# Kernel tuning notes

Measured on AMD Instinct MI355X. Metric: run time of the kernel, lower is better.

The kernel has to match this reference:

```python
"""Hybrid bidirectional encoder trunk (Hymba-style parallel head groups).

Each layer:
  h   = RMSNorm_pre(x)
  p   = h @ w_in                      # single combined input projection, columns split among groups
  yc  = short gated conv mixer on p[..., :3*D_CONV]   (8 heads x 64 channels)
  yf  = Re(2-D DFT over (positions, 64 group channels)) on p[..., 3*D_CONV:]  (8 channel groups x 64)
  m   = concat(HeadRMSNorm(yc), HeadRMSNorm(yf)) @ w_out
  x   = x + RMSNorm_post(m)
  f   = relu(RMSNorm_pre2(x) @ w_up)^2 @ w_down
  x   = x + RMSNorm_post2(f)

Inputs:  x_prompt (BATCH, SEQ, D_MODEL), x_sample (DEC_BATCH, DEC_SEQ, D_MODEL), per-layer weights stacked on a leading DEPTH axis.
Outputs: (y_prompt (BATCH, SEQ, D_MODEL), y_sample (DEC_BATCH, DEC_SEQ, D_MODEL)).
"""
import jax, jax.numpy as jnp
from jax import lax

D_MODEL = 1024
BATCH = 2
SEQ = 16384
DEPTH = 4
DEC_BATCH = 8
DEC_SEQ = 8192

D_MIX = D_MODEL
HEAD_DIM = 64
D_CONV = D_MIX // 2
D_FOURIER = D_MIX - D_CONV
N_CONV_HEADS = D_CONV // HEAD_DIM
N_FOURIER_GROUPS = D_FOURIER // HEAD_DIM
CONV_WIDTH = 3
D_FF = 4 * D_MODEL
D_IN_PROJ = 3 * D_CONV + D_FOURIER
EPS = 1e-6


def rms_norm(x, g):
    xf = x.astype(jnp.float32)
    y = xf * lax.rsqrt(jnp.mean(xf * xf, axis=-1, keepdims=True) + EPS)
    return (y * g.astype(jnp.float32)).astype(x.dtype)


def head_rms_norm(u, g, n_heads):
    b, s, d = u.shape
    uf = u.astype(jnp.float32).reshape(b, s, n_heads, d // n_heads)
    uf = uf * lax.rsqrt(jnp.mean(uf * uf, axis=-1, keepdims=True) + EPS)
    return (uf.reshape(b, s, d) * g.astype(jnp.float32)).astype(u.dtype)


def short_conv_mixer(u, conv_w):
    gate_b, gate_c, v = jnp.split(u, 3, axis=-1)
    z = gate_c * v
    zp = jnp.pad(z, ((0, 0), (1, 1), (0, 0)))
    conv = zp[:, :-2] * conv_w[0] + zp[:, 1:-1] * conv_w[1] + zp[:, 2:] * conv_w[2]
    return gate_b * conv


def fourier_mixer(u):
    b, s, d = u.shape
    ug = u.astype(jnp.float32).reshape(b, s, N_FOURIER_GROUPS, HEAD_DIM)
    yg = jnp.fft.fftn(ug, axes=(1, 3), norm="ortho").real
    return yg.reshape(b, s, d).astype(u.dtype)


def encoder_layer(x, g_mix_pre, w_in, conv_w, g_conv_out, g_fourier_out, w_out,
                  g_mix_post, g_mlp_pre, w_up, w_down, g_mlp_post):
    h = rms_norm(x, g_mix_pre)
    p = jnp.einsum("bsd,de->bse", h, w_in)
    yc = short_conv_mixer(p[..., :3 * D_CONV], conv_w)
    yf = fourier_mixer(p[..., 3 * D_CONV:])
    merged = jnp.concatenate(
        [head_rms_norm(yc, g_conv_out, N_CONV_HEADS),
         head_rms_norm(yf, g_fourier_out, N_FOURIER_GROUPS)], axis=-1)
    m = jnp.einsum("bse,ed->bsd", merged, w_out)
    x = x + rms_norm(m, g_mix_post)
    h2 = rms_norm(x, g_mlp_pre)
    a = jax.nn.relu(jnp.einsum("bsd,df->bsf", h2, w_up))
    f = jnp.einsum("bsf,fd->bsd", a * a, w_down)
    return x + rms_norm(f, g_mlp_post)


def run_trunk(x, g_mix_pre, w_in, conv_w, g_conv_out, g_fourier_out, w_out,
              g_mix_post, g_mlp_pre, w_up, w_down, g_mlp_post):
    for l in range(DEPTH):
        x = encoder_layer(x, g_mix_pre[l], w_in[l], conv_w[l], g_conv_out[l],
                          g_fourier_out[l], w_out[l], g_mix_post[l], g_mlp_pre[l],
                          w_up[l], w_down[l], g_mlp_post[l])
    return x


def setup_inputs(seed: int = 0) -> dict:
    key = jax.random.key(seed)
    ks = jax.random.split(key, 13)
    f32 = jnp.float32

    def gain(k, d):
        return 1.0 + 0.05 * jax.random.normal(k, (DEPTH, d), f32)

    return {
        "x_prompt": jax.random.normal(ks[0], (BATCH, SEQ, D_MODEL), f32),
        "x_sample": jax.random.normal(ks[1], (DEC_BATCH, DEC_SEQ, D_MODEL), f32),
        "g_mix_pre": gain(ks[2], D_MODEL),
        "w_in": jax.random.normal(ks[3], (DEPTH, D_MODEL, D_IN_PROJ), f32) * D_MODEL ** -0.5,
        "conv_w": jax.random.normal(ks[4], (DEPTH, CONV_WIDTH, D_CONV), f32) * CONV_WIDTH ** -0.5,
        "g_conv_out": gain(ks[5], D_CONV),
        "g_fourier_out": gain(ks[6], D_FOURIER),
        "w_out": jax.random.normal(ks[7], (DEPTH, D_MIX, D_MODEL), f32) * D_MIX ** -0.5,
        "g_mix_post": gain(ks[8], D_MODEL),
        "g_mlp_pre": gain(ks[9], D_MODEL),
        "w_up": jax.random.normal(ks[10], (DEPTH, D_MODEL, D_FF), f32) * D_MODEL ** -0.5,
        "w_down": jax.random.normal(ks[11], (DEPTH, D_FF, D_MODEL), f32) * D_FF ** -0.5,
        "g_mlp_post": gain(ks[12], D_MODEL),
    }


def reference(x_prompt, x_sample, g_mix_pre, w_in, conv_w, g_conv_out, g_fourier_out,
              w_out, g_mix_post, g_mlp_pre, w_up, w_down, g_mlp_post):
    y_prompt = run_trunk(x_prompt, g_mix_pre, w_in, conv_w, g_conv_out, g_fourier_out,
                         w_out, g_mix_post, g_mlp_pre, w_up, w_down, g_mlp_post)
    y_sample = run_trunk(x_sample, g_mix_pre, w_in, conv_w, g_conv_out, g_fourier_out,
                         w_out, g_mix_post, g_mlp_pre, w_up, w_down, g_mlp_post)
    return (y_prompt, y_sample)
```

## Files before the change

kernel.hip:

```cpp
#include <hip/hip_runtime.h>
#include <hip/hip_cooperative_groups.h>
#include <cstdio>
namespace cg = cooperative_groups;

#define LAS __attribute__((address_space(3)))
typedef unsigned short bf16_t;
typedef short bf16x8 __attribute__((ext_vector_type(8)));
typedef float f32x4 __attribute__((ext_vector_type(4)));
typedef float f32x2 __attribute__((ext_vector_type(2)));
typedef unsigned u32x4 __attribute__((ext_vector_type(4)));
typedef unsigned u32x2 __attribute__((ext_vector_type(2)));

constexpr int D = 1024, DIN = 2048, DFF = 4096, NL = 4;
constexpr int SP = 16384, BP = 2, SS = 8192, BS = 8;
constexpr int TP = BP * SP, TS = BS * SS, T = TP + TS;
constexpr float EPS = 1e-6f;
constexpr int NCH = 2;
constexpr int TCH = T / NCH;

constexpr size_t MiB = (size_t)1 << 20;
constexpr size_t WS_W = 1 * MiB;
constexpr size_t WL_IN = 0, WL_OUT = 4 * MiB, WL_UP = 6 * MiB, WL_DN = 14 * MiB, WL_SZ = 22 * MiB;
constexpr size_t WS_X = WS_W + NL * WL_SZ;
constexpr size_t WS_H = WS_X + (size_t)T * D * 2;
constexpr size_t WS_INTER = WS_H + (size_t)T * D * 2;
constexpr size_t WS_MF = WS_INTER + (size_t)T * 256 * 8;
constexpr size_t WS_RS = WS_MF + (size_t)T * D * 2;
constexpr size_t WS_END = WS_RS + 1 * MiB;

constexpr int LDS_STAGE = 131072, LDS_MISC = 139264, LDS_BYTES = LDS_MISC + 4096;
constexpr int NTHREADS = 512, NWAVES = 8;

struct Params {
    const float* xp; const float* xs; const float* g_mix_pre; const float* w_in; const float* conv_w;
    const float* g_conv_out; const float* g_fourier_out; const float* w_out; const float* g_mix_post;
    const float* g_mlp_pre; const float* w_up; const float* w_down; const float* g_mlp_post;
    float* out; unsigned char* ws;
};

__device__ __forceinline__ unsigned cvt_pk_bf16(float lo, float hi) { unsigned r; asm volatile("v_cvt_pk_bf16_f32 %0, %1, %2" : "=v"(r) : "v"(lo), "v"(hi)); return r; }
__device__ __forceinline__ float bf_lo(unsigned w) { return __uint_as_float(w << 16); }
__device__ __forceinline__ float bf_hi(unsigned w) { return __uint_as_float(w & 0xffff0000u); }
__device__ __forceinline__ float wave_sum(float v) {
#pragma unroll
    for (int o = 1; o < 64; o <<= 1) v += __shfl_xor(v, o);
    return v;
}
__device__ __forceinline__ void load8(const bf16_t* ptr, float (&v)[8]) {
    const u32x4 q = *(const u32x4*)ptr;
    v[0] = bf_lo(q.x); v[1] = bf_hi(q.x); v[2] = bf_lo(q.y); v[3] = bf_hi(q.y); v[4] = bf_lo(q.z); v[5] = bf_hi(q.z); v[6] = bf_lo(q.w); v[7] = bf_hi(q.w);
}

namespace pg8 {
constexpr int BM = 256, BK = 64, HALF = 128, HTB = HALF * BK * 2, STAGE_BYTES = 8 * HTB, NXCD = 8, WGM = 8;
__device__ __forceinline__ int lds_byte(int r, int c) { const int st = (r >> 4) * 2 + (c >> 5), rr = r & 15, cc = c & 31, ob = rr * 64 + cc * 2; return st * 1024 + (ob ^ (((ob >> 9) & 1) << 5)); }
__device__ __forceinline__ void stage_rc(int b, int& R, int& C) { const int st = b / 1024, sb = b % 1024, swz = sb ^ (((sb >> 9) & 1) << 5); R = (st >> 1) * 16 + swz / 64; C = (st & 1) * 32 + (swz % 64) / 2; }
__device__ __forceinline__ int perm32(int rho) { const int n = rho >> 4, i = rho & 15; return 8 * (i >> 2) + 4 * n + (i & 3); }

struct Unit { int pm, pn; };
struct Gemm { const bf16_t* A; const bf16_t* Bt; int M, N, K; const bf16_t* A2; int split; };

struct StaticOrder {
    int nM, nN, nwg, G, c;
    __device__ void init(int M, int N, int G_, int c_) { nM = M / BM; nN = N / BM; nwg = nM * nN; G = G_; c = c_; }
    __device__ bool next(int i, Unit& u) const {
        const long L = (long)i * G + c; if (L >= nwg) return false;
        int wgid = (int)L; { const int q = nwg / NXCD, r = nwg % NXCD, xcd = wgid % NXCD, off = wgid / NXCD; wgid = (xcd < r ? xcd * (q + 1) : r * (q + 1) + (xcd - r) * q) + off; }
        const int nig = WGM * nN, gid = wgid / nig, fm = gid * WGM, gsz = (nM - fm) < WGM ? (nM - fm) : WGM;
        u.pm = fm + ((wgid % nig) % gsz); u.pn = (wgid % nig) / gsz; return true;
    }
};

struct EpiBf16 {
    bf16_t* O; int ldc; int act; const float* rs; bf16_t* O2; int split;
    __device__ __forceinline__ void operator()(const f32x4 (&acc)[2][2][4][2], const Unit& u, int wr, int wc, int fr, int fq) const {
        const bool lo = u.pm < split; bf16_t* Ob = lo ? O : O2;
        const int grow0 = u.pm * BM + wr * 64 + fr, row0 = grow0 - (lo ? 0 : split * BM); const int col0 = u.pn * BM + wc * 32 + 8 * fq;
#pragma unroll
        for (int ai = 0; ai < 2; ++ai)
#pragma unroll
            for (int m = 0; m < 4; ++m) { bf16_t* rowp = Ob + (size_t)(row0 + ai * HALF + m * 16) * ldc + col0; const float sc = rs ? rs[grow0 + ai * HALF + m * 16] : 1.f;
#pragma unroll
                for (int bj = 0; bj < 2; ++bj) { f32x4 v0 = acc[ai][bj][m][0] * sc, v1 = acc[ai][bj][m][1] * sc;
                    if (act) {
#pragma unroll
                        for (int j = 0; j < 4; ++j) { const float a0 = fmaxf(v0[j], 0.f), a1 = fmaxf(v1[j], 0.f); v0[j] = a0 * a0; v1[j] = a1 * a1; } }
                    u32x4 w; w.x = cvt_pk_bf16(v0[0], v0[1]); w.y = cvt_pk_bf16(v0[2], v0[3]); w.z = cvt_pk_bf16(v1[0], v1[1]); w.w = cvt_pk_bf16(v1[2], v1[3]);
                    *(u32x4*)(rowp + bj * HALF) = w; } }
    }
};

template <class Epi, class Sched>
__device__ __forceinline__ void gemm_phase(LAS unsigned char* lds, const Gemm g, const Sched& S, const Epi& E) {
    int tid_ = threadIdx.x; asm volatile("" : "+v"(tid_));
    const int tid = tid_, wid = __builtin_amdgcn_readfirstlane(tid >> 6), lane = tid & 63, wr = wid >> 2, wc = wid & 3, fr = lane & 15, fq = lane >> 4;
    const int K = g.K, nt = K / BK;
    unsigned voffA[2], voffB[2];
#pragma unroll
    for (int i = 0; i < 2; ++i) { int R, C; stage_rc(tid * 16 + i * 8192, R, C); const int Rb = (R & ~31) + perm32(R & 31);
        voffA[i] = (unsigned)(R * K + C) * 2u; voffB[i] = (unsigned)(Rb * K + C) * 2u; }
    const size_t kstep = (size_t)(BK * 2);
    const size_t hstep = (size_t)HALF * K * 2;
    const size_t tstep = 2 * hstep;
    const unsigned ldsw = (unsigned)wid * 1024u;
    const int aoff = lds_byte(wr * 64 + fr, fq * 8), boff = lds_byte(wc * 32 + fr, fq * 8);
#define PG8_SA(b, h) (((b) * 2 + (h)) * HTB)
#define PG8_SB(b, h) ((4 + (b) * 2 + (h)) * HTB)
#define PG8_STAGE(bufoff, gbase, voff) do { _Pragma("unroll") for (int _i = 0; _i < 2; ++_i) \
        __builtin_amdgcn_global_load_lds((const unsigned*)((const char*)(gbase) + (voff)[_i]), (LAS unsigned*)(lds + (bufoff) + ldsw + _i * 8192), 16, 0, 0); } while (0)
#define PG8_LDA(dst, b, h) do { _Pragma("unroll") for (int m = 0; m < 4; ++m) _Pragma("unroll") for (int k = 0; k < 2; ++k) dst[m][k] = *(const LAS bf16x8*)(lds + PG8_SA(b, h) + aoff + m * 2048 + k * 1024); } while (0)
#define PG8_LDB(dst, b, h) do { _Pragma("unroll") for (int n = 0; n < 2; ++n) _Pragma("unroll") for (int k = 0; k < 2; ++k) dst[n][k] = *(const LAS bf16x8*)(lds + PG8_SB(b, h) + boff + n * 2048 + k * 1024); } while (0)
#define PG8_MMA(ai, bj, At, Bt) do { __builtin_amdgcn_s_setprio(1); _Pragma("unroll") for (int m = 0; m < 4; ++m) _Pragma("unroll") for (int n = 0; n < 2; ++n) _Pragma("unroll") for (int k = 0; k < 2; ++k) \
        acc[ai][bj][m][n] = __builtin_amdgcn_mfma_f32_16x16x32_bf16(Bt[n][k], At[m][k], acc[ai][bj][m][n], 0, 0, 0); __builtin_amdgcn_s_setprio(0); } while (0)
#define PG8_WAIT_V(n) asm volatile("s_waitcnt vmcnt(" #n ")" ::: "memory")
#define PG8_WAIT_L(n) asm volatile("s_waitcnt lgkmcnt(" #n ")" ::: "memory")
#define PG8_BAR __builtin_amdgcn_s_barrier()
#define PG8_SCHED __builtin_amdgcn_sched_barrier(0)
    Unit cur, nxt; int ui = 0;
    if (!S.next(0, cur)) return;
    f32x4 acc[2][2][4][2];
#pragma unroll
    for (int a = 0; a < 2; ++a)
#pragma unroll
        for (int b = 0; b < 2; ++b)
#pragma unroll
            for (int m = 0; m < 4; ++m)
#pragma unroll
                for (int n = 0; n < 2; ++n) acc[a][b][m][n] = (f32x4){0.f, 0.f, 0.f, 0.f};
    bf16x8 At[4][2], B0[2][2], B1[2][2];
#define PG8_APANEL(pm_) ((const char*)(((pm_) < g.split ? (unsigned long long)g.A : (unsigned long long)g.A2 - (unsigned long long)g.split * tstep) + (unsigned long long)(pm_) * tstep))
    const char* cA = PG8_APANEL(cur.pm); const char* cB = (const char*)g.Bt + (size_t)cur.pn * tstep;
    PG8_STAGE(PG8_SB(0, 0), cB, voffB); PG8_STAGE(PG8_SA(0, 0), cA, voffA); PG8_STAGE(PG8_SB(0, 1), cB + hstep, voffB); PG8_STAGE(PG8_SA(0, 1), cA + hstep, voffA);
    if (wr == 1) PG8_BAR;
    PG8_WAIT_V(4); PG8_BAR;
    PG8_STAGE(PG8_SB(1, 0), cB + kstep, voffB); PG8_STAGE(PG8_SA(1, 0), cA + kstep, voffA); PG8_STAGE(PG8_SB(1, 1), cB + hstep + kstep, voffB);
    PG8_WAIT_V(6); PG8_BAR;
    for (;;) {
        const bool has_next = S.next(ui + 1, nxt);
        const char* nA = has_next ? PG8_APANEL(nxt.pm) : cA; const char* nB = has_next ? (const char*)g.Bt + (size_t)nxt.pn * tstep : cB;
        for (int t = 0; t < nt; t += 2) {
            const bool last = (t == nt - 2);
            const char* a1 = cA + (size_t)(t + 1) * kstep;
            const char* a2 = last ? nA : cA + (size_t)(t + 2) * kstep; const char* b2 = last ? nB : cB + (size_t)(t + 2) * kstep;
            const char* a3 = a2 + kstep; const char* b3 = b2 + kstep;
            PG8_LDB(B0, 0, 0); PG8_SCHED; PG8_LDA(At, 0, 0); PG8_STAGE(PG8_SA(1, 1), a1 + hstep, voffA);
            PG8_WAIT_L(8); PG8_BAR; PG8_WAIT_L(0); PG8_MMA(0, 0, At, B0); PG8_BAR; PG8_SCHED;
            PG8_LDB(B1, 0, 1); PG8_STAGE(PG8_SB(0, 0), b2, voffB);
            PG8_BAR; PG8_WAIT_L(0); PG8_MMA(0, 1, At, B1); PG8_BAR;
            PG8_LDA(At, 0, 1); PG8_STAGE(PG8_SA(0, 0), a2, voffA);
            PG8_BAR; PG8_WAIT_L(0); PG8_MMA(1, 0, At, B0); PG8_BAR; PG8_SCHED;
            PG8_STAGE(PG8_SB(0, 1), b2 + hstep, voffB);
            PG8_WAIT_V(6); PG8_BAR; PG8_MMA(1, 1, At, B1); PG8_BAR;
            PG8_LDB(B0, 1, 0); PG8_SCHED; PG8_LDA(At, 1, 0); PG8_STAGE(PG8_SA(0, 1), a2 + hstep, voffA);
            PG8_WAIT_L(8); PG8_BAR; PG8_WAIT_L(0); PG8_MMA(0, 0, At, B0); PG8_BAR; PG8_SCHED;
            PG8_LDB(B1, 1, 1); PG8_STAGE(PG8_SB(1, 0), b3, voffB);
            PG8_BAR; PG8_WAIT_L(0); PG8_MMA(0, 1, At, B1); PG8_BAR;
            PG8_LDA(At, 1, 1); PG8_STAGE(PG8_SA(1, 0), a3, voffA);
            PG8_BAR; PG8_WAIT_L(0); PG8_MMA(1, 0, At, B0); PG8_BAR; PG8_SCHED;
            PG8_STAGE(PG8_SB(1, 1), b3 + hstep, voffB);
            PG8_WAIT_V(6); PG8_BAR; PG8_MMA(1, 1, At, B1); PG8_BAR;
        }
        E(acc, cur, wr, wc, fr, fq);
        if (!has_next) break;
#pragma unroll
        for (int a = 0; a < 2; ++a)
#pragma unroll
            for (int b = 0; b < 2; ++b)
#pragma unroll
                for (int m = 0; m < 4; ++m)
#pragma unroll
                    for (int n = 0; n < 2; ++n) acc[a][b][m][n] = (f32x4){0.f, 0.f, 0.f, 0.f};
        cur = nxt; cA = nA; cB = nB; ++ui;
    }
    PG8_WAIT_V(0);
    if (wr == 0) PG8_BAR;
    PG8_BAR;
#undef PG8_APANEL
#undef PG8_SA
#undef PG8_SB
#undef PG8_STAGE
#undef PG8_LDA
#undef PG8_LDB
#undef PG8_MMA
#undef PG8_WAIT_V
#undef PG8_WAIT_L
#undef PG8_BAR
#undef PG8_SCHED
}
}

__device__ __forceinline__ void p0_transpose_item(const float* W, int K, int ldN, int nblk, bf16_t* WT, const float* gain, LAS float* scr, int item, int lane) {
    const int kb = item / nblk, nb = item % nblk, k0 = 64 * kb, n0 = 32 * nb;
#pragma unroll 8
    for (int i = 0; i < 32; ++i) { const int kk = 2 * i + (lane >> 5); const float gk = gain ? gain[k0 + kk] : 1.f;
        scr[kk * 33 + (lane & 31)] = W[(size_t)(k0 + kk) * ldN + n0 + (lane & 31)] * gk; }
    asm volatile("s_waitcnt lgkmcnt(0)" ::: "memory");
    const int c = lane & 7;
#pragma unroll
    for (int j = 0; j < 4; ++j) { const int n = (lane >> 3) + 8 * j; const LAS float* s = scr + (8 * c) * 33 + n;
        u32x4 o; o.x = cvt_pk_bf16(s[0 * 33], s[1 * 33]); o.y = cvt_pk_bf16(s[2 * 33], s[3 * 33]); o.z = cvt_pk_bf16(s[4 * 33], s[5 * 33]); o.w = cvt_pk_bf16(s[6 * 33], s[7 * 33]);
        *(u32x4*)(WT + (size_t)(n0 + n) * K + k0 + 8 * c) = o; }
    asm volatile("s_waitcnt lgkmcnt(0)" ::: "memory");
}
__device__ __forceinline__ void p0_fold_item(const float* Win  , const float* gpre, bf16_t* WT  , const LAS float* tab, int item, int lane) {
    const int kb = item >> 3, g = item & 7, k = kb * 64 + lane;
    const float gk = gpre[k] * 0.125f;
    const f32x4* src = (const f32x4*)(Win + (size_t)k * DIN + 1536 + g * 64);
    float row[64];
#pragma unroll
    for (int i = 0; i < 16; ++i) { const f32x4 v = src[i]; row[4 * i] = v.x * gk; row[4 * i + 1] = v.y * gk; row[4 * i + 2] = v.z * gk; row[4 * i + 3] = v.w * gk; }
    for (int j = 0; j < 64; ++j) {
        const int cj = (j == 0) ? 0 : (j == 1 ? 32 : (j >> 1)), off = (j >= 2 && (j & 1)) ? 16 : 0;
        float acc = 0.f;
#pragma unroll
        for (int d = 0; d < 64; ++d) acc += row[d] * tab[(cj * d + off) & 63];
        WT[(size_t)(1536 + g * 64 + j) * D + k] = (bf16_t)(cvt_pk_bf16(acc, 0.f) & 0xffffu);
    }
}
__device__ __forceinline__ void x_row_init(const float* xrow, bf16_t* orow, float* rs, int lane) {
    const f32x4* xr = (const f32x4*)xrow + lane;
    f32x4 v[4]; float s = 0.f;
#pragma unroll
    for (int j = 0; j < 4; ++j) { v[j] = xr[64 * j]; s += (v[j].x * v[j].x + v[j].y * v[j].y) + (v[j].z * v[j].z + v[j].w * v[j].w); }
    const float rstd = rsqrtf(wave_sum(s) * (1.f / D) + EPS);
    u32x2* o8 = (u32x2*)orow + lane;
#pragma unroll
    for (int j = 0; j < 4; ++j) { u32x2 w; w.x = cvt_pk_bf16(v[j].x, v[j].y); w.y = cvt_pk_bf16(v[j].z, v[j].w); o8[64 * j] = w; }
    if (lane == 0) *rs = rstd;
}

template <int NR>
__device__ __forceinline__ void row_pass_rows(bf16_t* X, const bf16_t* MF, const float* gain, float* rs, float* outf, bool unscaled, int t0, int lane) {
    u32x4 xa[NR][2], ma[NR][2];
#pragma unroll
    for (int r = 0; r < NR; ++r) { const u32x4* xr = (const u32x4*)(X + (size_t)(t0 + r) * D); const u32x4* mr = (const u32x4*)(MF + (size_t)(t0 + r) * D);
        xa[r][0] = xr[lane]; xa[r][1] = xr[64 + lane]; ma[r][0] = mr[lane]; ma[r][1] = mr[64 + lane]; }
    float g[16];
    { const f32x4* g0 = (const f32x4*)(gain + lane * 8); const f32x4* g1 = (const f32x4*)(gain + 512 + lane * 8);
#pragma unroll
      for (int h = 0; h < 2; ++h) { const f32x4 a = g0[h], b = g1[h];
#pragma unroll
        for (int k = 0; k < 4; ++k) { g[4 * h + k] = a[k]; g[8 + 4 * h + k] = b[k]; } } }
#pragma unroll
    for (int r = 0; r < NR; ++r) {
        float x[16], m[16];
#pragma unroll
        for (int h = 0; h < 2; ++h) { const u32x4 xq = xa[r][h], mq = ma[r][h];
            x[8 * h + 0] = bf_lo(xq.x); x[8 * h + 1] = bf_hi(xq.x); x[8 * h + 2] = bf_lo(xq.y); x[8 * h + 3] = bf_hi(xq.y); x[8 * h + 4] = bf_lo(xq.z); x[8 * h + 5] = bf_hi(xq.z); x[8 * h + 6] = bf_lo(xq.w); x[8 * h + 7] = bf_hi(xq.w);
            m[8 * h + 0] = bf_lo(mq.x); m[8 * h + 1] = bf_hi(mq.x); m[8 * h + 2] = bf_lo(mq.y); m[8 * h + 3] = bf_hi(mq.y); m[8 * h + 4] = bf_lo(mq.z); m[8 * h + 5] = bf_hi(mq.z); m[8 * h + 6] = bf_lo(mq.w); m[8 * h + 7] = bf_hi(mq.w); }
        float sm = 0.f;
#pragma unroll
        for (int k = 0; k < 16; ++k) sm += m[k] * m[k];
        float eps_eff = EPS; if (unscaled) { const float rr = rs[t0 + r], r2 = rr * rr; eps_eff = EPS / (r2 * r2); }
        const float rm = rsqrtf(wave_sum(sm) * (1.f / D) + eps_eff);
        float s1 = 0.f;
#pragma unroll
        for (int k = 0; k < 16; ++k) { x[k] = x[k] + m[k] * rm * g[k]; s1 += x[k] * x[k]; }
        if (outf) {
            f32x4* o = (f32x4*)(outf + (size_t)(t0 + r) * D);
            o[lane * 2] = (f32x4){x[0], x[1], x[2], x[3]}; o[lane * 2 + 1] = (f32x4){x[4], x[5], x[6], x[7]};
            o[128 + lane * 2] = (f32x4){x[8], x[9], x[10], x[11]}; o[128 + lane * 2 + 1] = (f32x4){x[12], x[13], x[14], x[15]};
        } else {
            const float r1 = rsqrtf(wave_sum(s1) * (1.f / D) + EPS);
            u32x4* xo = (u32x4*)(X + (size_t)(t0 + r) * D);
            u32x4 w0, w1;
            w0.x = cvt_pk_bf16(x[0], x[1]); w0.y = cvt_pk_bf16(x[2], x[3]); w0.z = cvt_pk_bf16(x[4], x[5]); w0.w = cvt_pk_bf16(x[6], x[7]);
            w1.x = cvt_pk_bf16(x[8], x[9]); w1.y = cvt_pk_bf16(x[10], x[11]); w1.z = cvt_pk_bf16(x[12], x[13]); w1.w = cvt_pk_bf16(x[14], x[15]);
            xo[lane] = w0; xo[64 + lane] = w1;
            if (lane == 0) rs[t0 + r] = r1;
        }
    }
}

__device__ __forceinline__ void conv_wave_item(const bf16_t* p, const float* cw, bf16_t* Hm, int t0, int pos0, int S, int lane) {
    float w0[8], w1[8], w2[8];
    { const f32x4* a = (const f32x4*)(cw + lane * 8); const f32x4* b = (const f32x4*)(cw + 512 + lane * 8); const f32x4* c = (const f32x4*)(cw + 1024 + lane * 8);
#pragma unroll
      for (int h = 0; h < 2; ++h) { const f32x4 va = a[h], vb = b[h], vc = c[h];
#pragma unroll
        for (int k = 0; k < 4; ++k) { w0[4 * h + k] = va[k]; w1[4 * h + k] = vb[k]; w2[4 * h + k] = vc[k]; } } }
    float zp[8], zc[8], zn[8], ga[8], gb[8];
    const bf16_t* base = p + (size_t)t0 * DIN + lane * 8;
    if (pos0 == 0) {
#pragma unroll
        for (int k = 0; k < 8; ++k) zp[k] = 0.f;
    } else { load8(base - DIN + 512, ga); load8(base - DIN + 1024, gb);
#pragma unroll
        for (int k = 0; k < 8; ++k) zp[k] = ga[k] * gb[k]; }
    load8(base + 512, ga); load8(base + 1024, gb);
#pragma unroll
    for (int k = 0; k < 8; ++k) zc[k] = ga[k] * gb[k];
#pragma unroll 4
    for (int i = 0; i < 16; ++i) {
        const bf16_t* r = base + (size_t)i * DIN;
        if (pos0 + i + 1 == S) {
#pragma unroll
            for (int k = 0; k < 8; ++k) zn[k] = 0.f;
        } else { load8(r + DIN + 512, ga); load8(r + DIN + 1024, gb);
#pragma unroll
            for (int k = 0; k < 8; ++k) zn[k] = ga[k] * gb[k]; }
        load8(r, gb);
        float y[8], ss = 0.f;
#pragma unroll
        for (int k = 0; k < 8; ++k) { y[k] = gb[k] * (zp[k] * w0[k] + zc[k] * w1[k] + zn[k] * w2[k]); ss += y[k] * y[k]; }
        ss += __shfl_xor(ss, 1); ss += __shfl_xor(ss, 2); ss += __shfl_xor(ss, 4);
        const float rs = rsqrtf(ss * (1.f / 64.f) + EPS);
        u32x4 o; o.x = cvt_pk_bf16(y[0] * rs, y[1] * rs); o.y = cvt_pk_bf16(y[2] * rs, y[3] * rs); o.z = cvt_pk_bf16(y[4] * rs, y[5] * rs); o.w = cvt_pk_bf16(y[6] * rs, y[7] * rs);
        *(u32x4*)(Hm + (size_t)(t0 + i) * D + lane * 8) = o;
#pragma unroll
        for (int k = 0; k < 8; ++k) { zp[k] = zc[k]; zc[k] = zn[k]; }
    }
}

constexpr int XSTR = 272;
constexpr int RSTR = 34;
constexpr int LDS_XT = 0, LDS_R = 36864, LDS_OST = 106496;
#define LBAR() do { asm volatile("s_waitcnt lgkmcnt(0)" ::: "memory"); __builtin_amdgcn_s_barrier(); asm volatile("" ::: "memory"); } while (0)
__device__ __forceinline__ int seq_base(int bs) { return bs < BP ? bs * SP : TP + (bs - BP) * SS; }

__device__ __forceinline__ void dft_frags(bf16x8 (&Br)[4], bf16x8 (&Bi)[4], int log2n, int kt, int lane) {
    const int N = 1 << log2n, k = 16 * kt + (lane & 15); const float sc = 2.f / (float)N;
#pragma unroll
    for (int ks = 0; ks < 4; ++ks) { u32x4 wr, wi;
#pragma unroll
        for (int e2 = 0; e2 < 4; ++e2) { float c0, s0, c1, s1; const int n0 = 32 * ks + 8 * (lane >> 4) + 2 * e2;
            sincospif(-(float)((n0 * k) & (N - 1)) * sc, &s0, &c0); sincospif(-(float)(((n0 + 1) * k) & (N - 1)) * sc, &s1, &c1);
            wr[e2] = cvt_pk_bf16(c0, c1); wi[e2] = cvt_pk_bf16(s0, s1); }
        Br[ks] = __builtin_bit_cast(bf16x8, wr); Bi[ks] = __builtin_bit_cast(bf16x8, wi); }
}
__device__ __forceinline__ void xt_write(LAS unsigned char* xt, int rp, int ch, const u32x4 va, const u32x4 vb) {
    LAS unsigned char* base = xt + (8 * ch) * XSTR + ((((rp >> 2) ^ ch) << 4) + (rp & 3) * 4);
#pragma unroll
    for (int e2 = 0; e2 < 4; ++e2) {
        *(LAS unsigned*)(base + (2 * e2) * XSTR) = (va[e2] & 0xffffu) | (vb[e2] << 16);
        *(LAS unsigned*)(base + (2 * e2 + 1) * XSTR) = (va[e2] >> 16) | (vb[e2] & 0xffff0000u); }
}
__device__ __forceinline__ void dft_mfma(const LAS unsigned char* xt, int log2n, const bf16x8 (&Br)[4], const bf16x8 (&Bi)[4], f32x4 (&Pa)[4], f32x4 (&Qa)[4], int lane) {
#pragma unroll
    for (int it = 0; it < 4; ++it) { Pa[it] = (f32x4){0.f, 0.f, 0.f, 0.f}; Qa[it] = (f32x4){0.f, 0.f, 0.f, 0.f}; }
#pragma unroll
    for (int ks = 0; ks < 4; ++ks) if (ks < (1 << (log2n - 5))) {
#pragma unroll
        for (int it = 0; it < 4; ++it) { const int col = 16 * it + (lane & 15), gr = 4 * ks + (lane >> 4);
            const bf16x8 a = *(const LAS bf16x8*)(xt + col * XSTR + ((gr ^ (col >> 3)) << 4));
            Pa[it] = __builtin_amdgcn_mfma_f32_16x16x32_bf16(a, Br[ks], Pa[it], 0, 0, 0);
            Qa[it] = __builtin_amdgcn_mfma_f32_16x16x32_bf16(a, Bi[ks], Qa[it], 0, 0, 0); } }
}

__device__ __forceinline__ void p1_decode(int item, int& bs, int& g, int& n2, int& S, int& log2N2) {
    if (item < 2048) { bs = item >> 10; const int r = item & 1023; n2 = r >> 3; g = r & 7; S = SP; log2N2 = 7; }
    else { const int it = item - 2048; bs = BP + (it >> 9); const int r = it & 511; n2 = r >> 3; g = r & 7; S = SS; log2N2 = 6; }
}
__device__ __forceinline__ void p1_load(const bf16_t* p, int item, int rp, int ch, u32x4& va, u32x4& vb) {
    int bs, g, n2, S, l2; p1_decode(item, bs, g, n2, S, l2);
    const bf16_t* src = p + (size_t)(seq_base(bs) + ((2 * rp) << l2) + n2) * DIN + 1536 + g * 64 + ch * 8;
    va = *(const u32x4*)src; vb = *(const u32x4*)(src + ((size_t)DIN << l2));
}
__device__ __forceinline__ void fft_pass1(const bf16_t* p, bf16_t* inter, LAS unsigned char* lds, int bid, int G, int tid) {
    constexpr int NP1 = 2048 + 4096;
    const int lane = tid & 63, wave = __builtin_amdgcn_readfirstlane(tid >> 6), rp = tid >> 3, ch = tid & 7;
    bf16x8 Br[4], Bi[4]; dft_frags(Br, Bi, 7, wave, lane);
    u32x4 va, vb;
    if (bid < NP1) p1_load(p, bid, rp, ch, va, vb);
    int par = 0;
    for (int item = bid; item < NP1; item += G, par ^= 1) {
        LAS unsigned char* xt = lds + LDS_XT + par * (64 * XSTR);
        xt_write(xt, rp, ch, va, vb);
        if (item + G < NP1) p1_load(p, item + G, rp, ch, va, vb);
        LBAR();
        f32x4 Pa[4], Qa[4]; dft_mfma(xt, 7, Br, Bi, Pa, Qa, lane);
        int bs, g, n2, S, l2; p1_decode(item, bs, g, n2, S, l2);
        const int k1 = 16 * wave + (lane & 15), quad = lane >> 4;
        float sn, cs; sincospif(-2.0f * (float)(n2 * k1) / (float)S, &sn, &cs);
        bf16_t* dst = inter + ((size_t)seq_base(bs) * 8 + (size_t)g * S + ((size_t)k1 << l2) + n2) * 64 + 4 * quad;
#pragma unroll
        for (int it = 0; it < 4; ++it) {
            const float r0 = Pa[it][0] - Qa[it][1], i0 = Pa[it][1] + Qa[it][0], r1 = Pa[it][2] - Qa[it][3], i1 = Pa[it][3] + Qa[it][2];
            u32x2 w; w.x = cvt_pk_bf16(r0 * cs - i0 * sn, r0 * sn + i0 * cs); w.y = cvt_pk_bf16(r1 * cs - i1 * sn, r1 * sn + i1 * cs);
            *(u32x2*)(dst + 16 * it) = w; }
    }
    LBAR();
}

__device__ __forceinline__ void p2_decode(int item, int& bs, int& g, int& k1a, int& k1b, int& ip) {
    int r;
    if (item < 1024) { bs = item >> 9; r = item & 511; } else { const int it = item - 1024; bs = BP + (it >> 9); r = it & 511; }
    g = r >> 6; ip = r & 63; k1a = ip; k1b = ip == 0 ? 64 : 128 - ip;
}
template <int LOG2N>
__device__ __forceinline__ void fft_pass2(const bf16_t* inter, bf16_t* Hm, LAS unsigned char* lds, int item0, int item_end, int G, int tid) {
    constexpr int N2 = 1 << LOG2N, NTASK = N2 / 64, S = (LOG2N == 7) ? SP : SS;
    const int lane = tid & 63, wave = __builtin_amdgcn_readfirstlane(tid >> 6);
    bf16x8 Br[4], Bi[4]; dft_frags(Br, Bi, LOG2N, LOG2N == 7 ? wave : (wave & 3), lane);
    u32x4 va[NTASK], vb[NTASK];
#define P2_LOAD(item_) do { int bs_, g_, ka_, kb_, ip_; p2_decode(item_, bs_, g_, ka_, kb_, ip_); \
        const bf16_t* ib_ = inter + ((size_t)seq_base(bs_) * 8 + (size_t)g_ * S) * 64; \
        _Pragma("unroll") for (int j = 0; j < NTASK; ++j) { const int q = tid + NTHREADS * j, h = q / (4 * N2), r = q % (4 * N2), rp = r >> 3, ch = r & 7; \
            const bf16_t* src = ib_ + ((size_t)((h ? kb_ : ka_) * N2 + 2 * rp)) * 64 + ch * 8; va[j] = *(const u32x4*)src; vb[j] = *(const u32x4*)(src + 64); } } while (0)
    if (item0 < item_end) P2_LOAD(item0);
    LAS f32x2* R = (LAS f32x2*)(lds + LDS_R);
    LAS bf16_t* Ost = (LAS bf16_t*)(lds + LDS_OST);
    const float sc = rsqrtf((float)S);
    for (int item = item0; item < item_end; item += G) {
#pragma unroll
        for (int j = 0; j < NTASK; ++j) { const int q = tid + NTHREADS * j, h = q / (4 * N2), r = q % (4 * N2);
            xt_write(lds + LDS_XT + h * (64 * XSTR), r >> 3, r & 7, va[j], vb[j]); }
        if (item + G < item_end) P2_LOAD(item + G);
        LBAR();
        {
            f32x4 Pa[4], Qa[4]; const int quad = lane >> 4;
#pragma unroll
            for (int hh = 0; hh < (LOG2N == 7 ? 2 : 1); ++hh) {
                const int h = (LOG2N == 7) ? hh : (wave >> 2), kt = (LOG2N == 7) ? wave : (wave & 3);
                dft_mfma(lds + LDS_XT + h * (64 * XSTR), LOG2N, Br, Bi, Pa, Qa, lane);
                LAS f32x2* Rr = R + (h * N2 + 16 * kt + (lane & 15)) * RSTR + 2 * quad;
#pragma unroll
                for (int it = 0; it < 4; ++it)
                    *(LAS f32x4*)(Rr + 8 * it) = (f32x4){Pa[it][0] - Qa[it][1], Pa[it][1] + Qa[it][0], Pa[it][2] - Qa[it][3], Pa[it][3] + Qa[it][2]};
            }
        }
        LBAR();
        int bs, g, k1a, k1b, ip; p2_decode(item, bs, g, k1a, k1b, ip);
        const int tb = seq_base(bs);
        for (int idx = tid; idx < 2 * N2 * 32; idx += NTHREADS) {
            const int c = idx & 31, tl = idx >> 5, h = tl >> LOG2N, k2 = tl & (N2 - 1);
            const int ph = (ip == 0) ? h : 1 - h;
            const int k2p = (ip == 0 && h == 0) ? ((N2 - k2) & (N2 - 1)) : (N2 - 1 - k2);
            const f32x2 own = R[(h * N2 + k2) * RSTR + c], par = R[(ph * N2 + k2p) * RSTR + c];
            float v1 = (c == 0) ? 0.5f * (own.x + par.x) : own.x, v2 = (c == 0) ? 0.5f * (own.y + par.y) : par.x;
            v1 *= sc; v2 *= sc;
            float ss = v1 * v1 + v2 * v2;
            ss += __shfl_xor(ss, 1); ss += __shfl_xor(ss, 2); ss += __shfl_xor(ss, 4); ss += __shfl_xor(ss, 8); ss += __shfl_xor(ss, 16);
            const float rs = rsqrtf(ss * (1.f / 64.f) + EPS);
            Ost[tl * 64 + c] = (bf16_t)(cvt_pk_bf16(v1 * rs, 0.f) & 0xffffu);
            Ost[tl * 64 + (c == 0 ? 32 : 64 - c)] = (bf16_t)(cvt_pk_bf16(v2 * rs, 0.f) & 0xffffu);
        }
        LBAR();
        for (int idx = tid; idx < 2 * N2 * 8; idx += NTHREADS) {
            const int tl = idx >> 3, ch = idx & 7, h = tl >> LOG2N, k2 = tl & (N2 - 1);
            const int tok = tb + (h ? k1b : k1a) + 128 * k2;
            *(u32x4*)(Hm + (size_t)tok * D + 512 + g * 64 + ch * 8) = ((const LAS u32x4*)Ost)[idx];
        }
    }
    LBAR();
#undef P2_LOAD
}

#define XB_TMO      128
#define XB_XCNT(j)  (256  + 64 * (j))
#define XB_XSUB(j)  (1280 + 64 * (j))
#define XB_XGEN(j)  (2304 + 64 * (j))
#define XB_TOP      3328
#define XB_TOPGEN   3392
#define XCD_BAR_WORDS 3456
#define XB_SPIN_CAP (1u << 20)
__device__ __forceinline__ unsigned xb_ld(unsigned* p)              { return __hip_atomic_load(p, __ATOMIC_RELAXED, __HIP_MEMORY_SCOPE_AGENT); }
__device__ __forceinline__ unsigned xb_add(unsigned* p, unsigned v) { return __hip_atomic_fetch_add(p, v, __ATOMIC_RELAXED, __HIP_MEMORY_SCOPE_AGENT); }
__device__ __forceinline__ unsigned xb_xcc_id() { return (unsigned)__builtin_amdgcn_s_getreg((3 << 11) | 20) & 0xFu; }
#define XB_SPIN(cond, bar) do { unsigned _sp = 0; while (cond) { __builtin_amdgcn_s_sleep(1); \
    if ((++_sp & 255u) == 0u) { if (xb_ld(&(bar)[XB_TMO])) break; if (_sp > XB_SPIN_CAP) { atomicAdd(&(bar)[XB_TMO], 1u); break; } } } } while (0)
struct XcdBarrier { unsigned* bar; unsigned x; volatile LAS unsigned* st; };
__device__ __forceinline__ XcdBarrier xcd_barrier_post(unsigned* bar, volatile LAS unsigned* st) {
    XcdBarrier b; b.bar = bar; b.x = xb_xcc_id(); b.st = st;
    if (threadIdx.x == 0) (void)xb_add(&bar[XB_XCNT(b.x)], 1u);
    return b;
}
__device__ __forceinline__ void xcd_barrier_complete(unsigned* bar, unsigned x, unsigned& nloc, unsigned& nx) {
    const unsigned G = gridDim.x * gridDim.y * gridDim.z;
    unsigned sum, cnt, mine, sp = 0u;
    for (;;) {
        sum = 0u; cnt = 0u; mine = 0u;
#pragma unroll
        for (unsigned j = 0; j < 16; ++j) { const unsigned c = xb_ld(&bar[XB_XCNT(j)]); sum += c; cnt += (c > 0u) ? 1u : 0u; mine = (j == x) ? c : mine; }
        if (sum == G) break;
        __builtin_amdgcn_s_sleep(1);
        if ((++sp & 255u) == 0u) { if (xb_ld(&bar[XB_TMO])) break; if (sp > XB_SPIN_CAP) { atomicAdd(&bar[XB_TMO], 1u); break; } }
    }
    nloc = mine > 0u ? mine : 1u; nx = cnt > 0u ? cnt : 1u;
}
__device__ __forceinline__ void xcd_barrier(const XcdBarrier& b) {
    asm volatile("s_waitcnt vmcnt(0)" ::: "memory");
    __syncthreads();
    if (threadIdx.x == 0) {
        unsigned* bar = b.bar;
        __builtin_amdgcn_s_waitcnt(0);
        unsigned nloc = b.st[0], nx = b.st[1];
        if (nloc == 0u) { xcd_barrier_complete(bar, b.x, nloc, nx); b.st[0] = nloc; b.st[1] = nx; }
        const unsigned old = xb_add(&bar[XB_XSUB(b.x)], 1u);
        const unsigned gen = old / nloc;
        if (old + 1u == (gen + 1u) * nloc) {
            __builtin_amdgcn_fence(__ATOMIC_RELEASE, "agent");
            asm volatile("s_waitcnt vmcnt(0)" ::: "memory");
            const unsigned og = xb_add(&bar[XB_TOP], 1u);
            const unsigned tg = og / nx;
            if (og + 1u == (tg + 1u) * nx) xb_add(&bar[XB_TOPGEN], 1u);
            else XB_SPIN(xb_ld(&bar[XB_TOPGEN]) == tg, bar);
            __builtin_amdgcn_fence(__ATOMIC_ACQUIRE, "agent");
            xb_add(&bar[XB_XGEN(b.x)], 1u);
            asm volatile("s_waitcnt vmcnt(0)" ::: "memory");
        } else {
            XB_SPIN(xb_ld(&bar[XB_XGEN(b.x)]) == gen, bar);
            __builtin_amdgcn_fence(__ATOMIC_ACQUIRE, "agent");
            asm volatile("s_waitcnt vmcnt(0)" ::: "memory");
        }
    }
    __syncthreads();
}

__global__ void __launch_bounds__(NTHREADS, 2) fwd_megakernel(Params P) {
    extern __shared__ __attribute__((aligned(16))) unsigned char shm[];
    cg::grid_group grid = cg::this_grid();
    LAS unsigned char* lds = (LAS unsigned char*)shm;
    const int G = gridDim.x, bid = blockIdx.x, NGW = G * NWAVES;
#define FRESH() int tid = threadIdx.x; asm volatile("" : "+v"(tid)); const int lane = tid & 63, wave = __builtin_amdgcn_readfirstlane(tid >> 6), gw = bid * NWAVES + wave; (void)lane; (void)gw
#define TAB ((LAS float*)(lds + LDS_MISC))
    { FRESH();
      if (tid < 64) TAB[tid] = cospif((float)tid * (1.f / 32.f));
      if (tid < 4) ((volatile LAS unsigned*)(lds + LDS_MISC + 1024))[tid] = 0u; }
    __syncthreads();
    const XcdBarrier xbar = xcd_barrier_post((unsigned*)P.ws, (volatile LAS unsigned*)(lds + LDS_MISC + 1024));
#define GSYNC() xcd_barrier(xbar)

    unsigned char* ws = P.ws;
#define Xb ((bf16_t*)(ws + WS_X))
#define Hb ((bf16_t*)(ws + WS_H))
#define Pb ((bf16_t*)P.out)
#define Ib ((bf16_t*)(ws + WS_INTER))
#define MFb ((bf16_t*)(ws + WS_MF))
#define A0b ((bf16_t*)(ws + WS_H))
#define A1b ((bf16_t*)P.out)
#define RSb ((float*)(ws + WS_RS))

    {
        FRESH();
        LAS float* scr = (LAS float*)(lds + wave * 8704);
        constexpr int I_IN = 16 * 48, I_OUT = 16 * 32, I_UP = 16 * 128, I_DN = 64 * 32, I_F = 128, I_L = I_IN + I_OUT + I_UP + I_DN + I_F;
        for (int it = gw; it < NL * I_L; it += NGW) {
            const int l = it / I_L; int r = it % I_L;
            bf16_t* Wl = (bf16_t*)(ws + WS_W + (size_t)l * WL_SZ);
            const float* win = P.w_in + (size_t)l * D * DIN;
            if (r < I_IN) { p0_transpose_item(win, D, DIN, 48, Wl + WL_IN / 2, P.g_mix_pre + l * D, scr, r, lane); continue; } r -= I_IN;
            if (r < I_OUT) {
                const int kb = r / 32; const float* gsrc = kb < 8 ? P.g_conv_out + l * 512 : P.g_fourier_out + l * 512 - 512;
                p0_transpose_item(P.w_out + (size_t)l * D * D, D, D, 32, Wl + WL_OUT / 2, gsrc, scr, r, lane); continue; } r -= I_OUT;
            if (r < I_UP) { p0_transpose_item(P.w_up + (size_t)l * D * DFF, D, DFF, 128, Wl + WL_UP / 2, P.g_mlp_pre + l * D, scr, r, lane); continue; } r -= I_UP;
            if (r < I_DN) { p0_transpose_item(P.w_down + (size_t)l * DFF * D, DFF, D, 32, Wl + WL_DN / 2, nullptr, scr, r, lane); continue; } r -= I_DN;
            p0_fold_item(win, P.g_mix_pre + l * D, Wl + WL_IN / 2, TAB, r, lane);
        }
        for (int t = gw; t < T; t += NGW) x_row_init(t < TP ? P.xp + (size_t)t * D : P.xs + (size_t)(t - TP) * D, Xb + (size_t)t * D, RSb + t, lane);
    }
    grid.sync();

    for (int l = 0; l < NL; ++l) {
        const bf16_t* Wl = (const bf16_t*)(ws + WS_W + (size_t)l * WL_SZ);
        { pg8::Gemm g{Xb, Wl + WL_IN / 2, T, DIN, D, nullptr, 1 << 20}; pg8::StaticOrder S; S.init(T, DIN, G, bid); pg8::EpiBf16 E{Pb, DIN, 0, RSb, nullptr, 1 << 20};
          pg8::gemm_phase(lds, g, S, E); }
        GSYNC();
        {
            FRESH();
            constexpr int NCONV = T / 128;
            for (int it = bid; it < NCONV; it += G) { const int t0 = it * 128 + wave * 16; const int S = t0 < TP ? SP : SS; const int pos0 = t0 < TP ? (t0 & (SP - 1)) : ((t0 - TP) & (SS - 1));
                conv_wave_item(Pb, P.conv_w + (size_t)l * 3 * 512, Hb, t0, pos0, S, lane); }
            fft_pass1(Pb, Ib, lds, bid, G, tid);
        }
        GSYNC();
        { FRESH(); fft_pass2<7>(Ib, Hb, lds, bid, 1024, G, tid); }
        { FRESH(); fft_pass2<6>(Ib, Hb, lds, 1024 + bid, 1024 + 4096, G, tid); }
        GSYNC();
        { pg8::Gemm g{Hb, Wl + WL_OUT / 2, T, D, D, nullptr, 1 << 20}; pg8::StaticOrder S; S.init(T, D, G, bid); pg8::EpiBf16 E{MFb, D, 0, nullptr, nullptr, 1 << 20};
          pg8::gemm_phase(lds, g, S, E); }
        GSYNC();
        { FRESH();
          for (int t = gw * 4; t < T; t += NGW * 4) row_pass_rows<4>(Xb, MFb, P.g_mix_post + l * D, RSb, nullptr, false, t, lane); }
        GSYNC();
        { pg8::Gemm g{Xb, Wl + WL_UP / 2, T, DFF, D, nullptr, 1 << 20}; pg8::StaticOrder S; S.init(T, DFF, G, bid); pg8::EpiBf16 E{A0b, DFF, 1, nullptr, A1b, TCH / 256};
          pg8::gemm_phase(lds, g, S, E); }
        GSYNC();
        { pg8::Gemm g{A0b, Wl + WL_DN / 2, T, D, DFF, A1b, TCH / 256}; pg8::StaticOrder S; S.init(T, D, G, bid); pg8::EpiBf16 E{MFb, D, 0, nullptr, nullptr, 1 << 20};
          pg8::gemm_phase(lds, g, S, E); }
        GSYNC();
        { FRESH();
          float* outf = (l + 1 < NL) ? nullptr : P.out;
          for (int t = gw * 4; t < T; t += NGW * 4) row_pass_rows<4>(Xb, MFb, P.g_mlp_post + l * D, RSb, outf, true, t, lane); }
        if (l + 1 < NL) GSYNC();
    }
}

extern "C" void kernel_launch(void* const* d_in, const int* in_sizes, int n_in, void* d_out, int out_size, void* d_ws, size_t ws_size, hipStream_t stream) {
    static int grid_blocks = 0;
    if (grid_blocks == 0) {
        if (n_in != 13 || out_size != T * D || ws_size < WS_END) { fprintf(stderr, "kernel_launch: unexpected shapes (n_in %d, out %d, ws %zu, need %zu)\n", n_in, out_size, ws_size, (size_t)WS_END); grid_blocks = -1; return; }
        int dev = 0, cus = 0, per_cu = 0;
        hipGetDevice(&dev);
        hipDeviceGetAttribute(&cus, hipDeviceAttributeMultiprocessorCount, dev);
        if (hipFuncSetAttribute((const void*)fwd_megakernel, hipFuncAttributeMaxDynamicSharedMemorySize, LDS_BYTES) != hipSuccess) { fprintf(stderr, "kernel_launch: hipFuncSetAttribute failed\n"); grid_blocks = -1; return; }
        hipOccupancyMaxActiveBlocksPerMultiprocessor(&per_cu, (const void*)fwd_megakernel, NTHREADS, LDS_BYTES);
        if (per_cu < 1) { fprintf(stderr, "kernel_launch: occupancy query says %d blocks per CU\n", per_cu); per_cu = 1; }
        grid_blocks = cus * per_cu;
    }
    if (grid_blocks < 0) return;
    Params p{};
    p.xp = (const float*)d_in[0]; p.xs = (const float*)d_in[1]; p.g_mix_pre = (const float*)d_in[2]; p.w_in = (const float*)d_in[3]; p.conv_w = (const float*)d_in[4];
    p.g_conv_out = (const float*)d_in[5]; p.g_fourier_out = (const float*)d_in[6]; p.w_out = (const float*)d_in[7]; p.g_mix_post = (const float*)d_in[8];
    p.g_mlp_pre = (const float*)d_in[9]; p.w_up = (const float*)d_in[10]; p.w_down = (const float*)d_in[11]; p.g_mlp_post = (const float*)d_in[12];
    p.out = (float*)d_out; p.ws = (unsigned char*)d_ws;
    if (hipMemsetAsync(d_ws, 0, 16384, stream) != hipSuccess) { fprintf(stderr, "kernel_launch: memset failed\n"); return; }
    void* args[] = {&p};
    hipError_t e = hipLaunchCooperativeKernel((const void*)fwd_megakernel, dim3(grid_blocks), dim3(NTHREADS), args, LDS_BYTES, stream);
    if (e != hipSuccess) fprintf(stderr, "cooperative launch failed: %s (grid %d)\n", hipGetErrorString(e), grid_blocks);
}
```

Measured before the change: 10.86 ms.

## Fuse conv gate product into in-projection epilogue with interleaved weight layout

```diff
diff --git a/kernel.hip b/kernel.hip
--- a/kernel.hip
+++ b/kernel.hip
@@ -12,6 +12,7 @@
 typedef unsigned u32x2 __attribute__((ext_vector_type(2)));
 
 constexpr int D = 1024, DIN = 2048, DFF = 4096, NL = 4;
+constexpr int PLD = 1536;
 constexpr int SP = 16384, BP = 2, SS = 8192, BS = 8;
 constexpr int TP = BP * SP, TS = BS * SS, T = TP + TS;
 constexpr float EPS = 1e-6f;
@@ -72,6 +73,7 @@
 };
 
 struct EpiBf16 {
+    static constexpr bool FUSED = false;
     bf16_t* O; int ldc; int act; const float* rs; bf16_t* O2; int split;
     __device__ __forceinline__ void operator()(const f32x4 (&acc)[2][2][4][2], const Unit& u, int wr, int wc, int fr, int fq) const {
         const bool lo = u.pm < split; bf16_t* Ob = lo ? O : O2;
@@ -87,6 +89,29 @@
                         for (int j = 0; j < 4; ++j) { const float a0 = fmaxf(v0[j], 0.f), a1 = fmaxf(v1[j], 0.f); v0[j] = a0 * a0; v1[j] = a1 * a1; } }
                     u32x4 w; w.x = cvt_pk_bf16(v0[0], v0[1]); w.y = cvt_pk_bf16(v0[2], v0[3]); w.z = cvt_pk_bf16(v1[0], v1[1]); w.w = cvt_pk_bf16(v1[2], v1[3]);
                     *(u32x4*)(rowp + bj * HALF) = w; } }
+    }
+};
+
+
+struct EpiInProj {
+    static constexpr bool FUSED = false;
+    bf16_t* O; const float* rs;
+    __device__ __forceinline__ void operator()(const f32x4 (&acc)[2][2][4][2], const Unit& u, int wr, int wc, int fr, int fq) const {
+        const int row0 = u.pm * BM + wr * 64 + fr, sub = wc * 32 + 8 * fq;
+        const bool isz = (u.pn >= 2 && u.pn < 6);
+        const int cbase = isz ? 512 + (u.pn - 2) * 128 + sub : (u.pn < 2 ? u.pn * BM + sub : 1024 + (u.pn - 6) * BM + sub);
+#pragma unroll
+        for (int ai = 0; ai < 2; ++ai)
+#pragma unroll
+            for (int m = 0; m < 4; ++m) { const int row = row0 + ai * HALF + m * 16; bf16_t* rowp = O + (size_t)row * PLD + cbase; const float sc = rs[row];
+                if (isz) { const float s2 = sc * sc; const f32x4 z0 = acc[ai][0][m][0] * acc[ai][1][m][0] * s2, z1 = acc[ai][0][m][1] * acc[ai][1][m][1] * s2;
+                    u32x4 w; w.x = cvt_pk_bf16(z0[0], z0[1]); w.y = cvt_pk_bf16(z0[2], z0[3]); w.z = cvt_pk_bf16(z1[0], z1[1]); w.w = cvt_pk_bf16(z1[2], z1[3]);
+                    *(u32x4*)rowp = w; }
+                else {
+#pragma unroll
+                    for (int bj = 0; bj < 2; ++bj) { const f32x4 v0 = acc[ai][bj][m][0] * sc, v1 = acc[ai][bj][m][1] * sc;
+                        u32x4 w; w.x = cvt_pk_bf16(v0[0], v0[1]); w.y = cvt_pk_bf16(v0[2], v0[3]); w.z = cvt_pk_bf16(v1[0], v1[1]); w.w = cvt_pk_bf16(v1[2], v1[3]);
+                        *(u32x4*)(rowp + bj * HALF) = w; } } }
     }
 };
 
@@ -189,8 +214,10 @@
 }
 }
 
+template <bool INPROJ = false>
 __device__ __forceinline__ void p0_transpose_item(const float* W, int K, int ldN, int nblk, bf16_t* WT, const float* gain, LAS float* scr, int item, int lane) {
     const int kb = item / nblk, nb = item % nblk, k0 = 64 * kb, n0 = 32 * nb;
+    const int dn0 = !INPROJ || n0 < 512 ? n0 : (n0 < 1024 ? 512 + ((n0 - 512) >> 7) * 256 + ((n0 - 512) & 127) : 512 + ((n0 - 1024) >> 7) * 256 + 128 + ((n0 - 1024) & 127));
 #pragma unroll 8
     for (int i = 0; i < 32; ++i) { const int kk = 2 * i + (lane >> 5); const float gk = gain ? gain[k0 + kk] : 1.f;
         scr[kk * 33 + (lane & 31)] = W[(size_t)(k0 + kk) * ldN + n0 + (lane & 31)] * gk; }
@@ -199,7 +226,7 @@
 #pragma unroll
     for (int j = 0; j < 4; ++j) { const int n = (lane >> 3) + 8 * j; const LAS float* s = scr + (8 * c) * 33 + n;
         u32x4 o; o.x = cvt_pk_bf16(s[0 * 33], s[1 * 33]); o.y = cvt_pk_bf16(s[2 * 33], s[3 * 33]); o.z = cvt_pk_bf16(s[4 * 33], s[5 * 33]); o.w = cvt_pk_bf16(s[6 * 33], s[7 * 33]);
-        *(u32x4*)(WT + (size_t)(n0 + n) * K + k0 + 8 * c) = o; }
+        *(u32x4*)(WT + (size_t)(dn0 + n) * K + k0 + 8 * c) = o; }
     asm volatile("s_waitcnt lgkmcnt(0)" ::: "memory");
 }
 __device__ __forceinline__ void p0_fold_item(const float* Win  , const float* gpre, bf16_t* WT  , const LAS float* tab, int item, int lane) {
@@ -279,26 +306,20 @@
       for (int h = 0; h < 2; ++h) { const f32x4 va = a[h], vb = b[h], vc = c[h];
 #pragma unroll
         for (int k = 0; k < 4; ++k) { w0[4 * h + k] = va[k]; w1[4 * h + k] = vb[k]; w2[4 * h + k] = vc[k]; } } }
-    float zp[8], zc[8], zn[8], ga[8], gb[8];
-    const bf16_t* base = p + (size_t)t0 * DIN + lane * 8;
+    float zp[8], zc[8], zn[8], gb[8];
+    const bf16_t* base = p + (size_t)t0 * PLD + lane * 8;
     if (pos0 == 0) {
 #pragma unroll
         for (int k = 0; k < 8; ++k) zp[k] = 0.f;
-    } else { load8(base - DIN + 512, ga); load8(base - DIN + 1024, gb);
-#pragma unroll
-        for (int k = 0; k < 8; ++k) zp[k] = ga[k] * gb[k]; }
-    load8(base + 512, ga); load8(base + 1024, gb);
-#pragma unroll
-    for (int k = 0; k < 8; ++k) zc[k] = ga[k] * gb[k];
+    } else load8(base - PLD + 512, zp);
+    load8(base + 512, zc);
 #pragma unroll 4
     for (int i = 0; i < 16; ++i) {
-        const bf16_t* r = base + (size_t)i * DIN;
+        const bf16_t* r = base + (size_t)i * PLD;
         if (pos0 + i + 1 == S) {
 #pragma unroll
             for (int k = 0; k < 8; ++k) zn[k] = 0.f;
-        } else { load8(r + DIN + 512, ga); load8(r + DIN + 1024, gb);
-#pragma unroll
-            for (int k = 0; k < 8; ++k) zn[k] = ga[k] * gb[k]; }
+        } else load8(r + PLD + 512, zn);
         load8(r, gb);
         float y[8], ss = 0.f;
 #pragma unroll
@@ -353,8 +374,8 @@
 }
 __device__ __forceinline__ void p1_load(const bf16_t* p, int item, int rp, int ch, u32x4& va, u32x4& vb) {
     int bs, g, n2, S, l2; p1_decode(item, bs, g, n2, S, l2);
-    const bf16_t* src = p + (size_t)(seq_base(bs) + ((2 * rp) << l2) + n2) * DIN + 1536 + g * 64 + ch * 8;
-    va = *(const u32x4*)src; vb = *(const u32x4*)(src + ((size_t)DIN << l2));
+    const bf16_t* src = p + (size_t)(seq_base(bs) + ((2 * rp) << l2) + n2) * PLD + 1024 + g * 64 + ch * 8;
+    va = *(const u32x4*)src; vb = *(const u32x4*)(src + ((size_t)PLD << l2));
 }
 __device__ __forceinline__ void fft_pass1(const bf16_t* p, bf16_t* inter, LAS unsigned char* lds, int bid, int G, int tid) {
     constexpr int NP1 = 2048 + 4096;
@@ -539,7 +560,7 @@
             const int l = it / I_L; int r = it % I_L;
             bf16_t* Wl = (bf16_t*)(ws + WS_W + (size_t)l * WL_SZ);
             const float* win = P.w_in + (size_t)l * D * DIN;
-            if (r < I_IN) { p0_transpose_item(win, D, DIN, 48, Wl + WL_IN / 2, P.g_mix_pre + l * D, scr, r, lane); continue; } r -= I_IN;
+            if (r < I_IN) { p0_transpose_item<true>(win, D, DIN, 48, Wl + WL_IN / 2, P.g_mix_pre + l * D, scr, r, lane); continue; } r -= I_IN;
             if (r < I_OUT) {
                 const int kb = r / 32; const float* gsrc = kb < 8 ? P.g_conv_out + l * 512 : P.g_fourier_out + l * 512 - 512;
                 p0_transpose_item(P.w_out + (size_t)l * D * D, D, D, 32, Wl + WL_OUT / 2, gsrc, scr, r, lane); continue; } r -= I_OUT;
@@ -553,7 +574,7 @@
 
     for (int l = 0; l < NL; ++l) {
         const bf16_t* Wl = (const bf16_t*)(ws + WS_W + (size_t)l * WL_SZ);
-        { pg8::Gemm g{Xb, Wl + WL_IN / 2, T, DIN, D, nullptr, 1 << 20}; pg8::StaticOrder S; S.init(T, DIN, G, bid); pg8::EpiBf16 E{Pb, DIN, 0, RSb, nullptr, 1 << 20};
+        { pg8::Gemm g{Xb, Wl + WL_IN / 2, T, DIN, D, nullptr, 1 << 20}; pg8::StaticOrder S; S.init(T, DIN, G, bid); pg8::EpiInProj E{Pb, RSb};
           pg8::gemm_phase(lds, g, S, E); }
         GSYNC();
         {
```

Measured after the change: 10.82 ms. About the same (-0.3%).
